# Optimization experiments

Hardware: AMD Instinct MI355X
Metric: run time of the kernel (lower is better)

Reference implementation:

```python
import math
import jax
import jax.numpy as jnp
from jax import lax
import numpy as np

D_MODEL = 1024
BATCH = 16
SEQ = 4096
DEPTH = 4

CHUNK = 64
BLOCK_Q = 128
N_BRANCH = 4
HEAD_DIM = 64
BRANCH_HEADS = 4
BRANCH_WIDTH = BRANCH_HEADS * HEAD_DIM

LRU_WIDTH = BRANCH_WIDTH
LRU_BLOCKS = BRANCH_HEADS
LRU_BLOCK = LRU_WIDTH // LRU_BLOCKS
LRU_C = 8.0
CONV_W = 4
SB_HEADS = BRANCH_HEADS
SB_WIDTH = BRANCH_WIDTH
GDN_HEADS = BRANCH_HEADS
GDN_WIDTH = BRANCH_WIDTH
RW_HEADS = BRANCH_HEADS
RW_WIDTH = BRANCH_WIDTH
W_LORA = 32
A_LORA = 32
G_LORA = 64
RW_LN_EPS = 64e-5
FFN_DIM = 2816
FFN_CONV_W = 3
EPS = 1e-6

LRU_IN = (LRU_WIDTH, LRU_WIDTH)
SB_IN = (SB_WIDTH, SB_WIDTH, SB_WIDTH)
GDN_IN = (GDN_WIDTH, GDN_WIDTH, GDN_WIDTH, GDN_WIDTH, GDN_HEADS, GDN_HEADS)
RW_IN = (RW_WIDTH, RW_WIDTH, RW_WIDTH, W_LORA, A_LORA, G_LORA)
MIXER_IN = (sum(LRU_IN), sum(SB_IN), sum(GDN_IN), sum(RW_IN))
IN_DIM = sum(MIXER_IN)


def _split(t, widths):
    cuts = [int(v) for v in np.cumsum(widths)[:-1]]
    return jnp.split(t, cuts, axis=-1)


def rms_norm(x, g):
    xf = x.astype(jnp.float32)
    y = xf * lax.rsqrt(jnp.mean(xf * xf, axis=-1, keepdims=True) + EPS)
    return (y * g.astype(jnp.float32)).astype(x.dtype)


def l2_normalize(t):
    return t * lax.rsqrt(jnp.sum(t * t, axis=-1, keepdims=True) + EPS)


def causal_depthwise_conv(x, w):
    width, seq = w.shape[0], x.shape[1]
    xp = jnp.pad(x, ((0, 0), (width - 1, 0), (0, 0)))
    return sum(xp[:, j:j + seq] * w[j] for j in range(width))


def token_shift(x):
    return jnp.pad(x, ((0, 0), (1, 0), (0, 0)))[:, :-1]


def rg_lru_branch(p, conv_w, conv_b, w_r, b_r, w_i, b_i, lam):
    bsz, seq, _ = p.shape
    x_in, y_in = _split(p, LRU_IN)
    u = (causal_depthwise_conv(x_in, conv_w) + conv_b).astype(jnp.float32)
    ub = u.reshape(bsz, seq, LRU_BLOCKS, LRU_BLOCK)
    r = jax.nn.sigmoid(jnp.einsum('bsne,nef->bsnf', ub, w_r.astype(jnp.float32)).reshape(bsz, seq, LRU_WIDTH) + b_r)
    i = jax.nn.sigmoid(jnp.einsum('bsne,nef->bsnf', ub, w_i.astype(jnp.float32)).reshape(bsz, seq, LRU_WIDTH) + b_i)
    log_a = -LRU_C * r * jax.nn.softplus(-lam.astype(jnp.float32))
    a = jnp.exp(log_a)
    b = jnp.sqrt(-jnp.expm1(2.0 * log_a)) * (i * u)

    def combine(e1, e2):
        return (e1[0] * e2[0], e2[0] * e1[1] + e2[1])

    _, h = lax.associative_scan(combine, (a, b), axis=1)
    return (h * jax.nn.gelu(y_in.astype(jnp.float32))).astype(p.dtype)


def stick_breaking_branch(p):
    bsz, seq, _ = p.shape
    q, k, v = [t.reshape(bsz, seq, SB_HEADS, HEAD_DIM).astype(jnp.float32) for t in _split(p, SB_IN)]
    scale = HEAD_DIM ** -0.5
    blocks = []
    for blk in range(seq // BLOCK_Q):
        start, end = blk * BLOCK_Q, (blk + 1) * BLOCK_Q
        z = jnp.einsum('bqhd,bshd->bhqs', q[:, start:end], k[:, :end]) * scale
        t_pos = start + jnp.arange(BLOCK_Q)
        s_pos = jnp.arange(end)
        past = s_pos[None, :] < t_pos[:, None]
        neg_log_keep = jnp.where(past, jax.nn.softplus(z), 0.0)
        between = lax.cumsum(neg_log_keep, axis=3, reverse=True) - neg_log_keep
        weight = jnp.where(past, jnp.exp(jax.nn.log_sigmoid(z) - between), 0.0)
        blocks.append(jnp.einsum('bhqs,bshd->bqhd', weight, v[:, :end]))
    return jnp.concatenate(blocks, axis=1).reshape(bsz, seq, SB_WIDTH).astype(p.dtype)


def chunked_gated_delta_rule(q, k, v, g, beta):
    bsz, seq, nh, dk = q.shape
    dv = v.shape[-1]
    nc = seq // CHUNK

    def chunks(t):
        return t.reshape(bsz, nc, CHUNK, nh, t.shape[-1]).transpose(0, 3, 1, 2, 4)

    q, k, v = chunks(q), chunks(k), chunks(v)
    g = g.reshape(bsz, nc, CHUNK, nh).transpose(0, 3, 1, 2)
    beta = beta.reshape(bsz, nc, CHUNK, nh).transpose(0, 3, 1, 2)
    G = jnp.cumsum(g, axis=-1)
    pos = jnp.arange(CHUNK)
    incl = pos[:, None] >= pos[None, :]
    strict = pos[:, None] > pos[None, :]
    decay = jnp.exp(jnp.where(incl, G[..., :, None] - G[..., None, :], -jnp.inf))
    k_beta = k * beta[..., None]
    lower = jnp.where(strict, jnp.einsum('bhnid,bhnjd->bhnij', k_beta, k) * decay, 0.0)
    rhs = jnp.concatenate([v * beta[..., None], k_beta * jnp.exp(G)[..., None]], axis=-1)
    sol = lax.linalg.triangular_solve(lower + jnp.eye(CHUNK, dtype=lower.dtype), rhs,
                                      left_side=True, lower=True, unit_diagonal=True)
    u_intra, w_state = sol[..., :dv], sol[..., dv:]
    qk = jnp.einsum('bhnid,bhnjd->bhnij', q, k) * decay
    q_dec = q * jnp.exp(G)[..., None]
    G_last = G[..., -1:]
    k_dec = k * jnp.exp(G_last - G)[..., None]
    chunk_decay = jnp.exp(G_last[..., 0])

    def step(state, inp):
        u_i, w_i, qk_i, qd_i, kd_i, cd_i = inp
        u = u_i - jnp.einsum('bhik,bhkv->bhiv', w_i, state)
        o = jnp.einsum('bhik,bhkv->bhiv', qd_i, state) + jnp.einsum('bhij,bhjv->bhiv', qk_i, u)
        state = state * cd_i[..., None, None] + jnp.einsum('bhjk,bhjv->bhkv', kd_i, u)
        return state, o

    xs = tuple(jnp.moveaxis(t, 2, 0) for t in (u_intra, w_state, qk, q_dec, k_dec, chunk_decay))
    _, o = lax.scan(step, jnp.zeros((bsz, nh, dk, dv), q.dtype), xs)
    return o.transpose(1, 0, 3, 2, 4).reshape(bsz, seq, nh, dv)


def gated_deltanet_branch(p, conv_w, a_log, dt_bias, norm_g):
    bsz, seq, _ = p.shape
    q, k, v, z, a_in, b_in = _split(p, GDN_IN)
    qkv = jax.nn.silu(causal_depthwise_conv(jnp.concatenate([q, k, v], axis=-1), conv_w)).astype(jnp.float32)

    def heads(t):
        return t.reshape(bsz, seq, GDN_HEADS, HEAD_DIM)

    q, k, v = [heads(t) for t in jnp.split(qkv, 3, axis=-1)]
    q = l2_normalize(q) * (HEAD_DIM ** -0.5)
    k = l2_normalize(k)
    beta = jax.nn.sigmoid(b_in.astype(jnp.float32))
    g = -jnp.exp(a_log.astype(jnp.float32)) * jax.nn.softplus(a_in.astype(jnp.float32) + dt_bias.astype(jnp.float32))
    o = chunked_gated_delta_rule(q, k, v, g, beta)
    o = o * lax.rsqrt(jnp.mean(o * o, axis=-1, keepdims=True) + EPS) * norm_g.astype(jnp.float32)
    o = o * jax.nn.silu(heads(z.astype(jnp.float32)))
    return o.reshape(bsz, seq, GDN_WIDTH).astype(p.dtype)


def rwkv7_scan(r, w, k, v, kk, a):
    bsz, _, nh, hd = r.shape

    def step(state, inp):
        r_t, w_t, k_t, v_t, kk_t, a_t = inp
        sa = jnp.einsum('bhvk,bhk->bhv', state, -kk_t)
        state = (state * w_t[:, :, None, :] + sa[..., None] * (kk_t * a_t)[:, :, None, :]
                 + v_t[..., None] * k_t[:, :, None, :])
        return state, jnp.einsum('bhvk,bhk->bhv', state, r_t)

    xs = tuple(jnp.moveaxis(t, 1, 0) for t in (r, w, k, v, kk, a))
    _, y = lax.scan(step, jnp.zeros((bsz, nh, hd, hd), r.dtype), xs)
    return jnp.moveaxis(y, 0, 1)


def rwkv7_branch(p, mu, w0, w_up, a0, a_up, g_up, k_k, k_a, r_k, ln_g, ln_b):
    bsz, seq, _ = p.shape
    pf = p.astype(jnp.float32)
    pf = pf + (token_shift(pf) - pf) * mu
    r, k, v, xw, xa, xg = _split(pf, RW_IN)
    w_log = -jax.nn.softplus(-(w0 + jnp.tanh(xw) @ w_up)) - 0.5
    decay = jnp.exp(-jnp.exp(w_log))
    a = jax.nn.sigmoid(a0 + xa @ a_up)
    gate = jax.nn.sigmoid(xg) @ g_up

    def heads(t):
        return t.reshape(bsz, seq, RW_HEADS, HEAD_DIM)

    kk = l2_normalize(heads(k * k_k))
    k = k * (1.0 + (a - 1.0) * k_a)
    r_h, k_h, v_h = heads(r), heads(k), heads(v)
    y = rwkv7_scan(r_h, heads(decay), k_h, v_h, kk, heads(a))
    mean = jnp.mean(y, axis=-1, keepdims=True)
    var = jnp.mean(jnp.square(y - mean), axis=-1, keepdims=True)
    y = ((y - mean) * lax.rsqrt(var + RW_LN_EPS)).reshape(bsz, seq, RW_WIDTH) * ln_g + ln_b
    bonus = jnp.sum(r_h * k_h * r_k, axis=-1, keepdims=True) * v_h
    return ((y + bonus.reshape(bsz, seq, RW_WIDTH)) * gate).astype(p.dtype)


def conv_ffn(h, w_gate, w_up, conv_w, w_down):
    a = causal_depthwise_conv(h @ w_gate, conv_w)
    return (jax.nn.gelu(a) * (h @ w_up)) @ w_down


def setup_inputs(seed: int = 0) -> dict:
    key = jax.random.key(seed)
    keys = iter(jax.random.split(key, 64))
    f32 = jnp.float32
    L, D = DEPTH, D_MODEL

    def nrm(shape, scale):
        return jax.random.normal(next(keys), shape, f32) * scale

    def uni(shape, lo, hi):
        return jax.random.uniform(next(keys), shape, f32, lo, hi)

    x = nrm((BATCH, SEQ, D), 1.0)
    c = nrm((BATCH, D), 1.0)
    s = uni((L, LRU_WIDTH), 0.9, 0.999) ** (1.0 / LRU_C)
    lru_lambda = jnp.log(s) - jnp.log1p(-s)
    dt = jnp.exp(uni((L, GDN_HEADS), math.log(1e-3), math.log(1e-1)))
    gdn_dt_bias = dt + jnp.log(-jnp.expm1(-dt))
    return {
        'x': x,
        'c': c,
        'norm1_g': 1.0 + nrm((L, D), 0.02),
        'norm2_g': 1.0 + nrm((L, D), 0.02),
        'final_g': 1.0 + nrm((D,), 0.02),
        'w_ada': nrm((L, D, 6 * D), D ** -0.5),
        'b_ada': nrm((L, 6 * D), 0.02),
        'w_in': nrm((L, D, IN_DIM), D ** -0.5),
        'lru_conv_w': nrm((L, CONV_W, LRU_WIDTH), CONV_W ** -0.5),
        'lru_conv_b': nrm((L, LRU_WIDTH), 0.02),
        'lru_w_r': nrm((L, LRU_BLOCKS, LRU_BLOCK, LRU_BLOCK), LRU_BLOCK ** -0.5),
        'lru_b_r': nrm((L, LRU_WIDTH), 0.02),
        'lru_w_i': nrm((L, LRU_BLOCKS, LRU_BLOCK, LRU_BLOCK), LRU_BLOCK ** -0.5),
        'lru_b_i': nrm((L, LRU_WIDTH), 0.02),
        'lru_lambda': lru_lambda,
        'gdn_conv_w': nrm((L, CONV_W, 3 * GDN_WIDTH), CONV_W ** -0.5),
        'gdn_a_log': jnp.log(uni((L, GDN_HEADS), 1.0, 16.0)),
        'gdn_dt_bias': gdn_dt_bias,
        'gdn_norm_g': 1.0 + nrm((L, HEAD_DIM), 0.02),
        'rw_mu': uni((L, sum(RW_IN)), 0.0, 1.0),
        'rw_w0': uni((L, RW_WIDTH), -6.0, -1.0),
        'rw_w_up': nrm((L, W_LORA, RW_WIDTH), W_LORA ** -0.5),
        'rw_a0': nrm((L, RW_WIDTH), 0.1),
        'rw_a_up': nrm((L, A_LORA, RW_WIDTH), A_LORA ** -0.5),
        'rw_g_up': nrm((L, G_LORA, RW_WIDTH), G_LORA ** -0.5),
        'rw_k_k': 0.85 + nrm((L, RW_WIDTH), 0.05),
        'rw_k_a': 1.0 + nrm((L, RW_WIDTH), 0.05),
        'rw_r_k': nrm((L, RW_HEADS, HEAD_DIM), 0.1),
# ... rest of the reference not shown
```

## Files before the change

kernel.hip:

```cpp
#include <hip/hip_runtime.h>
#include <hip/hip_cooperative_groups.h>
#include <cstdio>
namespace cg = cooperative_groups;

typedef unsigned short bf16_t;
typedef short bf16x8 __attribute__((ext_vector_type(8)));
typedef short s16x4 __attribute__((ext_vector_type(4)));
typedef float f32x4 __attribute__((ext_vector_type(4)));
typedef float f32x16 __attribute__((ext_vector_type(16)));
typedef unsigned u32x4 __attribute__((ext_vector_type(4)));
#define DI __device__ __forceinline__

constexpr int NTOK = 65536, DM = 1024, SEQ = 4096, PSTR = 3328, FFN = 2816, AUS = 5632;
constexpr int C_LRU_X = 0, C_LRU_Y = 256, C_SB_Q = 512, C_SB_K = 768, C_SB_V = 1024;
constexpr int C_GDN_Q = 1280, C_GDN_Z = 2048, C_GDN_A = 2304, C_GDN_B = 2308, C_RW = 2312;
constexpr float EPSF = 1e-6f;
#ifndef MASK
#define MASK 0x1ffff
#endif
#ifndef REP_M1
#define REP_M1 1
#endif
#ifndef REP_M2
#define REP_M2 1
// ... 718 lines not shown
DI void rwkv_post(const Params& p, int l) {
  const bf16_t* P = (const bf16_t*)(p.ws + OFF_P);
  bf16_t* O = (bf16_t*)(p.ws + OFF_O);
  const bf16_t* RG = (const bf16_t*)(p.ws + OFF_L + 3 * GSZ);
  const float* BON = (const float*)(p.ws + OFF_BON);
  const int tid = otid(), lane = tid & 63, wv = tid >> 6;
  const float* mu = p.in[I_RMU] + (size_t)l * 896;
  const int nw = gridDim.x * 8;
  for (int task0 = (obid() * 8 + wv) * 4; task0 < NTOK * 4; task0 += nw * 4) {
    float yv[4], vv[4], gv[4], bv[4];
#pragma unroll
    for (int q = 0; q < 4; ++q) {
      const int task = task0 + q; const size_t tok = task >> 2; const int hd = task & 3, hc = hd * 64 + lane;
      yv[q] = bf2f(O[tok * DM + 768 + hc]);
      const bf16_t cur = P[tok * PSTR + C_RW + 512 + hc];
      const bf16_t prev = (tok % SEQ) ? P[(tok - 1) * PSTR + C_RW + 512 + hc] : (bf16_t)0;
      vv[q] = mixf(cur, prev, mu[512 + hc]);
      gv[q] = bf2f(RG[tok * 256 + hc]); bv[q] = BON[tok * 4 + hd];
    }
#pragma unroll
    for (int q = 0; q < 4; ++q) {
      const int task = task0 + q; const size_t tok = task >> 2; const int hd = task & 3, hc = hd * 64 + lane;
      const float mean = wave_sum(yv[q]) * (1.f / 64.f);
      const float d = yv[q] - mean;
      const float var = wave_sum(d * d) * (1.f / 64.f);
      const float yn = d * rsqrtf(var + 64e-5f) * p.in[I_RLG][l * 256 + hc] + p.in[I_RLB][l * 256 + hc];
      O[tok * DM + 768 + hc] = f2bf((yn + bv[q] * vv[q]) * gv[q]);
    }
  }
}

DI void sb_item(const Params& p, int item, char* smem) {
  const bf16_t* P = (const bf16_t*)(p.ws + OFF_P);
  bf16_t* O = (bf16_t*)(p.ws + OFF_O);
  const int qt = item & 15, hd = (item >> 4) & 3, b = item >> 6;
  const int tid = otid(), lane = tid & 63, wv = tid >> 6, r = lane & 31, h = lane >> 5;
  bf16_t* Vt = (bf16_t*)(smem + wv * 8704);
  const int q0 = qt * 256 + wv * 32;
  const int sq = q0 + r;
  const size_t tokb = (size_t)b * SEQ;
  bf16x8 qf[4];
#pragma unroll
  for (int ks = 0; ks < 4; ++ks) qf[ks] = *(const bf16x8*)(P + (tokb + sq) * PSTR + C_SB_Q + hd * 64 + ks * 16 + h * 8);
  f32x16 accO[2];
#pragma unroll
  for (int i = 0; i < 16; ++i) { accO[0][i] = 0.f; accO[1][i] = 0.f; }
  float Prun = 1.f;
  bf16x8 kf[2][4];
  const int kt0 = (q0 + 31) >> 6;
#define SBKLOAD(kt_) { _Pragma("unroll") for (int m = 0; m < 2; ++m) _Pragma("unroll") for (int ks = 0; ks < 4; ++ks) \
    kf[m][ks] = *(const bf16x8*)(P + (tokb + (kt_) * 64 + 32 * m + r) * PSTR + C_SB_K + hd * 64 + ks * 16 + h * 8); }
  SBKLOAD(kt0);
  for (int kt = kt0; kt >= 0; --kt) {
    const int k0 = kt * 64;
    bf16x8 vr[8];
#pragma unroll
    for (int it = 0; it < 8; ++it) vr[it] = *(const bf16x8*)(P + (tokb + k0 + it * 8 + (lane >> 3)) * PSTR + C_SB_V + hd * 64 + (lane & 7) * 8);
    f32x16 acc[2];
#pragma unroll
    for (int m = 0; m < 2; ++m) {
#pragma unroll
      for (int i = 0; i < 16; ++i) acc[m][i] = 0.f;
#pragma unroll
      for (int ks = 0; ks < 4; ++ks) acc[m] = mfma32(kf[m][ks], qf[ks], acc[m]);
    }
    if (kt > 0) SBKLOAD(kt - 1);
    float om[2][16];
#pragma unroll
    for (int m = 0; m < 2; ++m)
#pragma unroll
      for (int i = 0; i < 16; ++i) {
        const int key = k0 + 32 * m + crow(i, h);
        const float z = fmaxf(acc[m][i] * 0.125f, -80.f);
        const float e = __expf(-z);
        const float sg = __builtin_amdgcn_rcpf(1.f + e);
        const bool valid = key < sq;
        acc[m][i] = valid ? sg : 0.f;
        om[m][i] = valid ? e * sg : 1.f;
      }
    float gp[8];
#pragma unroll
    for (int q = 0; q < 8; ++q) {
      const int m = q >> 2, g = q & 3;
      gp[q] = (om[m][4 * g] * om[m][4 * g + 1]) * (om[m][4 * g + 2] * om[m][4 * g + 3]);
    }
    float run = 1.f;
#pragma unroll
    for (int q = 7; q >= 0; --q) {
      const int m = q >> 2, g = q & 3;
      const float pg = __shfl_xor(gp[q], 32);
      const float f3 = Prun * run * (h == 0 ? pg : 1.f);
      const float f2 = f3 * om[m][4 * g + 3], f1 = f2 * om[m][4 * g + 2], f0 = f1 * om[m][4 * g + 1];
      acc[m][4 * g + 3] *= f3; acc[m][4 * g + 2] *= f2; acc[m][4 * g + 1] *= f1; acc[m][4 * g + 0] *= f0;
      run *= gp[q] * pg;
    }
    Prun *= run;
    __builtin_amdgcn_wave_barrier();
#pragma unroll
    for (int it = 0; it < 8; ++it) {
      const int key = it * 8 + (lane >> 3), chv = lane & 7;
#pragma unroll
      for (int e = 0; e < 8; ++e) Vt[(chv * 8 + e) * 68 + key] = (bf16_t)vr[it][e];
    }
    __builtin_amdgcn_wave_barrier();
#pragma unroll
    for (int m = 0; m < 2; ++m)
#pragma unroll
      for (int s2 = 0; s2 < 2; ++s2) {
        uint4 uu = {pack2(acc[m][8 * s2 + 0], acc[m][8 * s2 + 1]), pack2(acc[m][8 * s2 + 2], acc[m][8 * s2 + 3]),
                    pack2(acc[m][8 * s2 + 4], acc[m][8 * s2 + 5]), pack2(acc[m][8 * s2 + 6], acc[m][8 * s2 + 7])};
        const bf16x8 pb = __builtin_bit_cast(bf16x8, uu);
#pragma unroll
        for (int dt = 0; dt < 2; ++dt) {
          const bf16_t* vp = Vt + (32 * dt + r) * 68 + 32 * m + 16 * s2 + 4 * h;
          s16x4 lo = *(const s16x4*)vp, hi = *(const s16x4*)(vp + 8);
          bf16x8 va = __builtin_shufflevector(lo, hi, 0, 1, 2, 3, 4, 5, 6, 7);
          accO[dt] = mfma32(va, pb, accO[dt]);
        }
      }
    __builtin_amdgcn_wave_barrier();
    if (__ballot(Prun > 1e-37f) == 0ull) break;
  }
#undef SBKLOAD
#pragma unroll
  for (int dt = 0; dt < 2; ++dt)
#pragma unroll
    for (int g = 0; g < 4; ++g) {
      const int d = 32 * dt + 8 * g + 4 * h;
      uint2 o = {pack2(accO[dt][4 * g], accO[dt][4 * g + 1]), pack2(accO[dt][4 * g + 2], accO[dt][4 * g + 3])};
      *(uint2*)(O + (tokb + sq) * DM + 256 + hd * 64 + d) = o;
    }
}

DI int frag_off(int row, int k) {
  const int rt = row >> 4, fr = row & 15, ks = k >> 5, kk = k & 31, hi = kk >> 4, fq = (kk & 15) >> 2, j = (kk & 3) + 4 * hi;
  return ((rt * 2 + ks) * 64 + fq * 16 + fr) * 8 + j;
}
DI int frag_off8(int row, int k0) {
  const int rt = row >> 4, fr = row & 15, ks = k0 >> 5, kk = k0 & 31, hi = kk >> 4, fq = (kk & 15) >> 2;
  return ((rt * 2 + ks) * 64 + fq * 16 + fr) * 8 + 4 * hi;
}
DI void gdn_intra_item(const Params& p, int l, int item, char* smem) {
  const bf16_t* P = (const bf16_t*)(p.ws + OFF_P);
  const int hp = item & 1, c = (item >> 1) & 63, b = item >> 7;
  const int tid = otid(), lane = tid & 63;
  bf16_t* Kb = (bf16_t*)smem;
  bf16_t* Qb = Kb + 2 * 64 * 72;
  bf16_t* Vb = Qb + 2 * 64 * 72;
  float* Lm = (float*)(smem + 3 * 2 * 64 * 72 * 2);
  float* Gs = Lm + 2 * 4096;
  float* Bs = Gs + 128;
  const size_t tok0 = (size_t)b * SEQ + c * 64;
  const float* cw = p.in[I_GCW] + (size_t)l * 4 * 768;
  {
    const int t = tid >> 3, cg = tid & 7;
#pragma unroll 1
    for (int it = 0; it < 6; ++it) {
      const int hh = it / 3, which = it % 3, head = hp * 2 + hh;
      const int ccol = which * 256 + head * 64 + cg * 8;
      float acc[8];
#pragma unroll
      for (int e = 0; e < 8; ++e) acc[e] = 0.f;
#pragma unroll
      for (int j = 0; j < 4; ++j) {
        const int s = c * 64 + t - 3 + j;
        if (s >= 0) {
          bf16x8 xv = *(const bf16x8*)(P + ((size_t)b * SEQ + s) * PSTR + C_GDN_Q + ccol);
          f32x4 wa = *(const f32x4*)(cw + j * 768 + ccol), wb = *(const f32x4*)(cw + j * 768 + ccol + 4);
#pragma unroll
          for (int e = 0; e < 4; ++e) { acc[e] += wa[e] * bf2f((bf16_t)xv[e]); acc[e + 4] += wb[e] * bf2f((bf16_t)xv[e + 4]); }
        }
      }
      float ss = 0.f;
#pragma unroll
      for (int e = 0; e < 8; ++e) { acc[e] = siluf_(acc[e]); ss += acc[e] * acc[e]; }
      ss += __shfl_xor(ss, 1); ss += __shfl_xor(ss, 2); ss += __shfl_xor(ss, 4);
      float sc = 1.f;
      if (which == 0) sc = rsqrtf(ss + EPSF) * 0.125f;
      else if (which == 1) sc = rsqrtf(ss + EPSF);
      uint4 ov = {pack2(acc[0] * sc, acc[1] * sc), pack2(acc[2] * sc, acc[3] * sc), pack2(acc[4] * sc, acc[5] * sc), pack2(acc[6] * sc, acc[7] * sc)};
      bf16_t* dst = (which == 0 ? Qb : (which == 1 ? Kb : Vb)) + (hh * 64 + t) * 72 + cg * 8;
      *(uint4*)dst = ov;
    }
  }
  if (tid < 128) {
    const int hh = tid >> 6, t = lane, head = hp * 2 + hh;
    const float a_in = bf2f(P[(tok0 + t) * PSTR + C_GDN_A + head]);
    const float b_in = bf2f(P[(tok0 + t) * PSTR + C_GDN_B + head]);
    const float beta = sigmoidf_(b_in);
    float g = -__expf(p.in[I_GAL][l * 4 + head]) * softplusf_(a_in + p.in[I_GDT][l * 4 + head]);
#pragma unroll
    for (int d = 1; d < 64; d <<= 1) { float v = __shfl_up(g, d); if (lane >= d) g += v; }
    Gs[hh * 64 + t] = g; Bs[hh * 64 + t] = beta;
  }
  __syncthreads();
  const int hh = tid >> 8, lt = tid & 255, head = hp * 2 + hh;
  const size_t ih = ((size_t)(b * 4 + head)) * 64 + c;
  bf16_t* GW = (bf16_t*)(p.ws + OFF_G) + ih * 4096;
  bf16_t* GQD = (bf16_t*)(p.ws + OFF_G + GSZ) + ih * 4096;
  bf16_t* GQK = (bf16_t*)(p.ws + OFF_G + 2 * GSZ) + ih * 4096;
  bf16_t* GKD = (bf16_t*)(p.ws + OFF_G + 3 * GSZ) + ih * 4096;
  bf16_t* GU = (bf16_t*)(p.ws + OFF_G + 4 * GSZ) + ih * 4096;
  float* GCD = (float*)(p.ws + OFF_GCD);
  const float* Gh = Gs + hh * 64; const float* Bh = Bs + hh * 64;
  {
    const int wq = (tid >> 6) & 3, ti = wq >> 1, tj = wq & 1, r = lane & 31, h = lane >> 5;
    f32x16 akk, aqk;
#pragma unroll
    for (int i = 0; i < 16; ++i) { akk[i] = 0.f; aqk[i] = 0.f; }
    if (ti >= tj) {
#pragma unroll
      for (int ks = 0; ks < 4; ++ks) {
        bf16x8 ka = *(const bf16x8*)(Kb + (hh * 64 + 32 * ti + r) * 72 + ks * 16 + h * 8);
        bf16x8 qa = *(const bf16x8*)(Qb + (hh * 64 + 32 * ti + r) * 72 + ks * 16 + h * 8);
        bf16x8 kb = *(const bf16x8*)(Kb + (hh * 64 + 32 * tj + r) * 72 + ks * 16 + h * 8);
        akk = mfma32(ka, kb, akk);
        aqk = mfma32(qa, kb, aqk);
      }
    }
    const int j = 32 * tj + r;
    const float Gj = Gh[j];
#pragma unroll
    for (int i_ = 0; i_ < 16; ++i_) {
      const int i = 32 * ti + crow(i_, h);
      const float dec = (i >= j) ? __expf(Gh[i] - Gj) : 0.f;
      Lm[hh * 4096 + i * 64 + j] = (i > j) ? Bh[i] * akk[i_] * dec : 0.f;
      GQK[frag_off(i, j)] = f2bf((i >= j) ? aqk[i_] * dec : 0.f);
    }
  }
  __syncthreads();
  if (lt < 128) {
    const int cc = lt;
    float x[64];
    if (cc < 64) {
#pragma unroll
      for (int i = 0; i < 64; ++i) x[i] = bf2f(Vb[(hh * 64 + i) * 72 + cc]) * Bh[i];
    } else {
#pragma unroll
      for (int i = 0; i < 64; ++i) x[i] = bf2f(Kb[(hh * 64 + i) * 72 + cc - 64]) * Bh[i] * __expf(Gh[i]);
    }
    const float* Lh = Lm + hh * 4096;
#pragma unroll
    for (int i = 1; i < 64; ++i) {
      float s = x[i];
#pragma unroll
      for (int j4 = 0; j4 < (i + 3) / 4; ++j4) {
        const f32x4 lv = *(const f32x4*)(Lh + i * 64 + j4 * 4);
#pragma unroll
        for (int e = 0; e < 4; ++e) if (j4 * 4 + e < i) s -= lv[e] * x[j4 * 4 + e];
      }
      x[i] = s;
    }
    if (cc < 64) {
      const int split = cc >> 4, fr = cc & 15;
#pragma unroll
      for (int i4 = 0; i4 < 16; ++i4) {
        uint2 ov = {pack2(x[4 * i4], x[4 * i4 + 1]), pack2(x[4 * i4 + 2], x[4 * i4 + 3])};
        *(uint2*)(GU + ((split * 4 + (i4 >> 2)) * 64 + (i4 & 3) * 16 + fr) * 4) = ov;
      }
    } else {
#pragma unroll
      for (int i = 0; i < 64; ++i) GW[frag_off(i, cc - 64)] = f2bf(x[i]);
    }
  } else {
    const int q_ = lt - 128;
    const float Glast = Gh[63];
#pragma unroll
    for (int i = 0; i < 4; ++i) {
      const int q = q_ + 128 * i; const int pos = q >> 3, kc = q & 7;
      bf16x8 qv = *(const bf16x8*)(Qb + (hh * 64 + pos) * 72 + kc * 8);
      const float eg = __expf(Gh[pos]);
      uint4 ov = {pack2(bf2f((bf16_t)qv[0]) * eg, bf2f((bf16_t)qv[1]) * eg), pack2(bf2f((bf16_t)qv[2]) * eg, bf2f((bf16_t)qv[3]) * eg),
                  pack2(bf2f((bf16_t)qv[4]) * eg, bf2f((bf16_t)qv[5]) * eg), pack2(bf2f((bf16_t)qv[6]) * eg, bf2f((bf16_t)qv[7]) * eg)};
      { const int fo = frag_off8(pos, kc * 8); uint2 o0 = {ov.x, ov.y}, o1 = {ov.z, ov.w}; *(uint2*)(GQD + fo) = o0; *(uint2*)(GQD + fo + 128) = o1; }
    }
#pragma unroll
    for (int i = 0; i < 4; ++i) {
      const int q = q_ + 128 * i; const int k = q >> 3, pc = q & 7;
      float o[8];
#pragma unroll
      for (int e = 0; e < 8; ++e) { const int pos = pc * 8 + e; o[e] = bf2f(Kb[(hh * 64 + pos) * 72 + k]) * __expf(Glast - Gh[pos]); }
      uint4 ov = {pack2(o[0], o[1]), pack2(o[2], o[3]), pack2(o[4], o[5]), pack2(o[6], o[7])};
      { const int fo = frag_off8(k, pc * 8); uint2 o0 = {ov.x, ov.y}, o1 = {ov.z, ov.w}; *(uint2*)(GKD + fo) = o0; *(uint2*)(GKD + fo + 128) = o1; }
    }
    if (q_ == 0) GCD[ih] = __expf(Glast);
  }
}

DI void gdn_rec_item(const Params& p, int l, int b, int head, char* smem) {
  const bf16_t* P = (const bf16_t*)(p.ws + OFF_P);
  bf16_t* O = (bf16_t*)(p.ws + OFF_O);
  float* SS = (float*)(smem + 81920);
  const int tid = otid(), lane = tid & 63, wv = tid >> 6, fr = lane & 15, fq = lane >> 4;
  const int split = wv & 3;
  const bool active = wv < 4;
  const float ng = p.in[I_GNG][l * 64 + split * 16 + fr];
  const float* GCD = (const float*)(p.ws + OFF_GCD);
  const size_t ih0 = ((size_t)(b * 4 + head)) * 64;
  f32x4 S[4];
#pragma unroll
  for (int kt = 0; kt < 4; ++kt) S[kt] = (f32x4){0.f, 0.f, 0.f, 0.f};
  u32x4 lr[10];
#pragma unroll
  for (int i = 0; i < 10; ++i) lr[i] = (u32x4){0u, 0u, 0u, 0u};
  const int lq = (wv & 3) * 64 + lane;
#define GLOADC(c_)                                                                              \
  {                                                                                             \
    _Pragma("unroll") for (int i = 0; i < 10; ++i) {                                            \
      const int q_ = lq + 256 * i; const int a_ = q_ >> 9, o_ = q_ & 511;                       \
      lr[i] = *(const u32x4*)((const bf16_t*)(p.ws + OFF_G + (size_t)a_ * GSZ) + (ih0 + (c_)) * 4096 + o_ * 8); \
    }                                                                                           \
  }
#define LSTORE(buf_)                                                                            \
  {                                                                                             \
    _Pragma("unroll") for (int i = 0; i < 10; ++i) {                                            \
      const int q_ = lq + 256 * i;                                                              \
      *(u32x4*)(smem + (buf_) * 40960 + q_ * 16) = lr[i];                                       \
    }                                                                                           \
  }
#define BAR_LDS() { asm volatile("s_waitcnt lgkmcnt(0)" ::: "memory"); __builtin_amdgcn_s_barrier(); asm volatile("" ::: "memory"); }
  float cdn = 0.f;
  if (!active) { GLOADC(0); LSTORE(0); GLOADC(1); }
  else cdn = GCD[ih0];
  BAR_LDS();
#pragma unroll 1
  for (int c = 0; c < 64; ++c) {
    f32x4 acco[4];
    if (active) {
      const char* bufp = smem + (c & 1) * 40960;
      const float cd = cdn;
      if (c + 1 < 64) cdn = GCD[ih0 + c + 1];
      float zr[16];
#pragma unroll
      for (int rt = 0; rt < 4; ++rt)
#pragma unroll
        for (int j = 0; j < 4; ++j) {
          const size_t tok = (size_t)b * SEQ + c * 64 + 16 * rt + 4 * fq + j;
          zr[rt * 4 + j] = bf2f(P[tok * PSTR + C_GDN_Z + head * 64 + split * 16 + fr]);
        }
      bf16x8 bS[2];
#pragma unroll
      for (int ks = 0; ks < 2; ++ks) {
        uint4 uu = {pack2(S[2 * ks][0], S[2 * ks][1]), pack2(S[2 * ks][2], S[2 * ks][3]), pack2(S[2 * ks + 1][0], S[2 * ks + 1][1]), pack2(S[2 * ks + 1][2], S[2 * ks + 1][3])};
        bS[ks] = __builtin_bit_cast(bf16x8, uu);
      }
      f32x4 u[4];
#pragma unroll
      for (int rt = 0; rt < 4; ++rt) {
        f32x4 aw = {0.f, 0.f, 0.f, 0.f};
        acco[rt] = (f32x4){0.f, 0.f, 0.f, 0.f};
#pragma unroll
        for (int ks = 0; ks < 2; ++ks) {
          const bf16x8 wa = *(const bf16x8*)(bufp + ((rt * 2 + ks) * 64 + lane) * 16);
          const bf16x8 qa = *(const bf16x8*)(bufp + 8192 + ((rt * 2 + ks) * 64 + lane) * 16);
          aw = mfma16(wa, bS[ks], aw); acco[rt] = mfma16(qa, bS[ks], acco[rt]);
        }
        const s16x4 uv = *(const s16x4*)(bufp + 32768 + ((split * 4 + rt) * 64 + lane) * 8);
#pragma unroll
        for (int j = 0; j < 4; ++j) u[rt][j] = bf2f((bf16_t)uv[j]) - aw[j];
      }
      bf16x8 bU[2];
#pragma unroll
      for (int ks = 0; ks < 2; ++ks) {
        uint4 uu = {pack2(u[2 * ks][0], u[2 * ks][1]), pack2(u[2 * ks][2], u[2 * ks][3]), pack2(u[2 * ks + 1][0], u[2 * ks + 1][1]), pack2(u[2 * ks + 1][2], u[2 * ks + 1][3])};
        bU[ks] = __builtin_bit_cast(bf16x8, uu);
      }
#pragma unroll
      for (int rt = 0; rt < 4; ++rt) {
        f32x4 sn = S[rt] * cd;
#pragma unroll
        for (int ks = 0; ks < 2; ++ks) {
          const bf16x8 qa = *(const bf16x8*)(bufp + 16384 + ((rt * 2 + ks) * 64 + lane) * 16);
          const bf16x8 ka = *(const bf16x8*)(bufp + 24576 + ((rt * 2 + ks) * 64 + lane) * 16);
          acco[rt] = mfma16(qa, bU[ks], acco[rt]); sn = mfma16(ka, bU[ks], sn);
        }
        S[rt] = sn;
      }
#pragma unroll
      for (int rt = 0; rt < 4; ++rt)
#pragma unroll
        for (int j = 0; j < 4; ++j) {
          float s = acco[rt][j] * acco[rt][j];
          s += __shfl_xor(s, 1); s += __shfl_xor(s, 2); s += __shfl_xor(s, 4); s += __shfl_xor(s, 8);
          if (fr == 0) SS[(c & 1) * 256 + split * 64 + 16 * rt + 4 * fq + j] = s;
        }
      BAR_LDS();
      const float* ssb = SS + (c & 1) * 256;
#pragma unroll
      for (int rt = 0; rt < 4; ++rt)
#pragma unroll
        for (int j = 0; j < 4; ++j) {
          const int pos = 16 * rt + 4 * fq + j;
          const float tot = ssb[pos] + ssb[64 + pos] + ssb[128 + pos] + ssb[192 + pos];
          const float rn = rsqrtf(tot * (1.f / 64.f) + EPSF);
          const size_t tok = (size_t)b * SEQ + c * 64 + pos;
          O[tok * DM + 512 + head * 64 + split * 16 + fr] = f2bf(acco[rt][j] * rn * ng * siluf_(zr[rt * 4 + j]));
        }
    } else {
      if (c + 1 < 64) LSTORE((c + 1) & 1);
      if (c + 2 < 64) GLOADC(c + 2);
      BAR_LDS();
    }
  }
#undef GLOADC
#undef LSTORE
#undef BAR_LDS
}

DI void lru_item(const Params& p, int l, int item, char* smem, const int mode) {
  const bf16_t* P = (const bf16_t*)(p.ws + OFF_P);
  bf16_t* O = (bf16_t*)(p.ws + OFF_O);
  float* CA = (float*)(p.ws + OFF_LCA);
  float* CH = (float*)(p.ws + OFF_LCH);
  bf16_t* XS = (bf16_t*)smem;
  float* U = (float*)(smem + 34816);
  float* XC = (float*)(smem + 34816 + 65536);
  const int b = item >> 6, ct = item & 63;
  const int tid = otid(), sc = tid >> 8, c = tid & 255;
  for (int i = 0; i < 5; ++i) {
    const int q = tid + NTHR * i;
    if (q < 67 * 32) {
      const int row = q >> 5, cc = q & 31;
      const int s = ct * 64 - 3 + row;
      uint4 v = {0u, 0u, 0u, 0u};
      if (s >= 0) v = *(const uint4*)(P + ((size_t)b * SEQ + s) * PSTR + C_LRU_X + cc * 8);
      *(uint4*)(XS + row * 256 + cc * 8) = v;
    }
  }
  float carry = 0.f;
  if (mode == 1) {
    float A = 1.f, hh = 0.f;
    const float* ca = CA + ((size_t)b * 128 + sc * ct) * 256 + c;
    const float* chp = CH + ((size_t)b * 128 + sc * ct) * 256 + c;
    int k = 0;
    for (; k + 8 <= ct; k += 8) {
      float av[8], hv[8];
#pragma unroll
      for (int e = 0; e < 8; ++e) { av[e] = ca[(size_t)(k + e) * 256]; hv[e] = chp[(size_t)(k + e) * 256]; }
#pragma unroll
      for (int e = 0; e < 8; ++e) { hh = av[e] * hh + hv[e]; A *= av[e]; }
    }
    for (; k < ct; ++k) { const float a_ = ca[(size_t)k * 256], h_ = chp[(size_t)k * 256]; hh = a_ * hh + h_; A *= a_; }
    XC[(sc * 256 + c) * 2] = A; XC[(sc * 256 + c) * 2 + 1] = hh;
  }
  __syncthreads();
  if (mode == 1) {
    const float h0 = XC[c * 2 + 1], A1 = XC[(256 + c) * 2], h1 = XC[(256 + c) * 2 + 1];
    carry = A1 * h0 + h1;
    if (sc == 1) carry = CA[((size_t)b * 128 + 2 * ct) * 256 + c] * carry + CH[((size_t)b * 128 + 2 * ct) * 256 + c];
  }
  {
    const float cb = p.in[I_LCB][l * 256 + c];
    const float c0 = p.in[I_LCW][(l * 4 + 0) * 256 + c], c1 = p.in[I_LCW][(l * 4 + 1) * 256 + c],
                c2 = p.in[I_LCW][(l * 4 + 2) * 256 + c], c3 = p.in[I_LCW][(l * 4 + 3) * 256 + c];
    for (int t = sc * 32; t < sc * 32 + 32; ++t)
      U[t * 256 + c] = cb + c0 * bf2f(XS[t * 256 + c]) + c1 * bf2f(XS[(t + 1) * 256 + c]) + c2 * bf2f(XS[(t + 2) * 256 + c]) + c3 * bf2f(XS[(t + 3) * 256 + c]);
  }
  __syncthreads();
  {
    const int n = c >> 6, f = c & 63;
    float wr[64], wi[64];
    {
      const float* wrp = p.in[I_LWR] + (((size_t)l * 4 + n) * 64) * 64 + f;
      const float* wip = p.in[I_LWI] + (((size_t)l * 4 + n) * 64) * 64 + f;
      asm volatile("" : "+v"(wrp), "+v"(wip));
#pragma unroll
      for (int e = 0; e < 64; ++e) { wr[e] = wrp[e * 64]; wi[e] = wip[e * 64]; }
    }
    const float br = p.in[I_LBR][l * 256 + c], bi = p.in[I_LBI][l * 256 + c];
    const float lamsp = softplusf_(-p.in[I_LLAM][l * 256 + c]);
    float hl = carry, ac = 1.f;
    for (int t = sc * 32; t < sc * 32 + 32; ++t) {
      float ar = br, ai = bi;
#pragma unroll
      for (int e4 = 0; e4 < 16; ++e4) {
        const f32x4 uu = *(const f32x4*)(U + t * 256 + n * 64 + e4 * 4);
#pragma unroll
        for (int e = 0; e < 4; ++e) { ar += uu[e] * wr[e4 * 4 + e]; ai += uu[e] * wi[e4 * 4 + e]; }
      }
      const float rg = sigmoidf_(ar), ig = sigmoidf_(ai);
      const float la = -8.f * rg * lamsp;
      const float a = __expf(la);
      const float bb = sqrtf(fmaxf(0.f, 1.f - __expf(2.f * la))) * (ig * U[t * 256 + c]);
      hl = a * hl + bb; ac *= a;
      if (mode == 1) {
        const size_t tok = (size_t)b * SEQ + ct * 64 + t;
        const float y = bf2f(P[tok * PSTR + C_LRU_Y + c]);
        O[tok * DM + c] = f2bf(hl * geluf_(y));
      }
    }
    if (mode == 0) {
      const int ck = ct * 2 + sc;
      CA[((size_t)b * 128 + ck) * 256 + c] = ac; CH[((size_t)b * 128 + ck) * 256 + c] = hl;
    }
  }
}


#define XB_TMO      128
#define XB_XCNT(j)  (256  + 64 * (j))
#define XB_XSUB(j)  (1280 + 64 * (j))
#define XB_XGEN(j)  (2304 + 64 * (j))
#define XB_TOP      3328
#define XB_TOPGEN   3392
#define XCD_BAR_WORDS 3456
#define XB_SPIN_CAP (1u << 18)
#define XLAS __attribute__((address_space(3)))
DI unsigned xb_ld(unsigned* p)              { return __hip_atomic_load(p, __ATOMIC_RELAXED, __HIP_MEMORY_SCOPE_AGENT); }
DI unsigned xb_add(unsigned* p, unsigned v) { return __hip_atomic_fetch_add(p, v, __ATOMIC_RELAXED, __HIP_MEMORY_SCOPE_AGENT); }
DI unsigned xb_xcc_id() { return (unsigned)__builtin_amdgcn_s_getreg((3 << 11) | 20) & 0xFu; }
#define XB_SPIN(cond, bar) do { unsigned _sp = 0; while (cond) { __builtin_amdgcn_s_sleep(1); \
    if ((++_sp & 255u) == 0u) { if (xb_ld(&(bar)[XB_TMO])) break; if (_sp > XB_SPIN_CAP) { atomicAdd(&(bar)[XB_TMO], 1u); break; } } } } while (0)
struct XcdBarrier { unsigned* bar; unsigned x; volatile XLAS unsigned* st; };
DI XcdBarrier xcd_barrier_post(unsigned* bar, volatile XLAS unsigned* st) {
  XcdBarrier b; b.bar = bar; b.x = xb_xcc_id(); b.st = st;
  if (threadIdx.x == 0) (void)xb_add(&bar[XB_XCNT(b.x)], 1u);
  return b;
}
DI void xcd_barrier_complete(unsigned* bar, unsigned x, unsigned& nloc, unsigned& nx) {
  const unsigned G = gridDim.x * gridDim.y * gridDim.z;
  unsigned sum, cnt, mine, sp = 0u;
  for (;;) {
    sum = 0u; cnt = 0u; mine = 0u;
#pragma unroll
    for (unsigned j = 0; j < 16; ++j) { const unsigned c = xb_ld(&bar[XB_XCNT(j)]); sum += c; cnt += (c > 0u) ? 1u : 0u; mine = (j == x) ? c : mine; }
    if (sum == G) break;
    __builtin_amdgcn_s_sleep(1);
    if ((++sp & 255u) == 0u) { if (xb_ld(&bar[XB_TMO])) break; if (sp > XB_SPIN_CAP) { atomicAdd(&bar[XB_TMO], 1u); break; } }
  }
  nloc = mine > 0u ? mine : 1u; nx = cnt > 0u ? cnt : 1u;
}
DI void xcd_barrier(const XcdBarrier& b) {
  asm volatile("s_waitcnt vmcnt(0)" ::: "memory");
  __syncthreads();
  if (threadIdx.x == 0) {
    unsigned* bar = b.bar;
    __builtin_amdgcn_s_waitcnt(0);
    unsigned nloc = b.st[0], nx = b.st[1];
    if (nloc == 0u) { xcd_barrier_complete(bar, b.x, nloc, nx); b.st[0] = nloc; b.st[1] = nx; }
    const unsigned old = xb_add(&bar[XB_XSUB(b.x)], 1u);
    const unsigned gen = old / nloc;
    if (old + 1u == (gen + 1u) * nloc) {
      __builtin_amdgcn_fence(__ATOMIC_RELEASE, "agent");
      asm volatile("s_waitcnt vmcnt(0)" ::: "memory");
      const unsigned og = xb_add(&bar[XB_TOP], 1u);
      const unsigned tg = og / nx;
      if (og + 1u == (tg + 1u) * nx) xb_add(&bar[XB_TOPGEN], 1u);
      else XB_SPIN(xb_ld(&bar[XB_TOPGEN]) == tg, bar);
      __builtin_amdgcn_fence(__ATOMIC_ACQUIRE, "agent");
      xb_add(&bar[XB_XGEN(b.x)], 1u);
      asm volatile("s_waitcnt vmcnt(0)" ::: "memory");
    } else {
      XB_SPIN(xb_ld(&bar[XB_XGEN(b.x)]) == gen, bar);
      __builtin_amdgcn_fence(__ATOMIC_ACQUIRE, "agent");
      asm volatile("s_waitcnt vmcnt(0)" ::: "memory");
    }
  }
  __syncthreads();
}

__global__ void __launch_bounds__(NTHR) mega(Params p) {
  extern __shared__ __attribute__((aligned(16))) char smem[];
  cg::grid_group grid = cg::this_grid();
  const int tid = threadIdx.x;
  bf16_t* H = (bf16_t*)(p.ws + OFF_H);
  bf16_t* PB = (bf16_t*)(p.ws + OFF_P);
  PG_LAS unsigned char* lds = (PG_LAS unsigned char*)smem;
  volatile XLAS unsigned* xst = (volatile XLAS unsigned*)(smem + 131072);
  if (tid < 2) xst[tid] = 0u;
  __syncthreads();
  const XcdBarrier xb = xcd_barrier_post((unsigned*)(p.ws + OFF_BAR), xst);

  for (int rep = 0; rep < REP_MISC; ++rep) {
  if (MASK & 1) phase_mod(p, smem);
  grid.sync();
  }
  for (int l = 0; l < 4; ++l) {
    const float* xcur = (l == 0) ? p.in[I_X] : p.out;
    for (int rep = 0; rep < REP_MISC; ++rep) {
    if (MASK & 2) phase_convert(p, l, smem);
    if (MASK & 4) phase_norm(p, xcur, p.in[I_N1G] + l * 1024, l, 1024, 0, H, nullptr);
    xcd_barrier(xb);
    }
    for (int rep = 0; rep < REP_G; ++rep) {
    if (MASK & 8) { pg::Order<1> S; S.init(NTOK, PSTR, gridDim.x, blockIdx.x); pg::EpiBf16<0> E{PB, PSTR, nullptr};
      pg::gemm_phase(lds, H, DM, (const bf16_t*)(p.ws + OFF_WIN), 1024, S, E); }
    xcd_barrier(xb);
    }
    for (int rep = 0; rep < REP_M1; ++rep) {
    for (int it = blockIdx.x; it < 5120; it += gridDim.x) {
      if (it < 2048) { if (MASK & 32) gdn_intra_item(p, l, it, smem); }
      else if (it < 3072) { }
      else if (it < 4096) { if (MASK & 128) lru_item(p, l, it - 3072, smem, 0); }
      else { if (MASK & 16) rw_prep_item(p, l, it - 4096, smem); }
      __syncthreads();
    }
    xcd_barrier(xb);
    }
    for (int rep = 0; rep < REP_M2; ++rep) {
    if (blockIdx.x < 128) {
      if (MASK & 16) rwkv_scan_item(p, l, blockIdx.x >> 3, (blockIdx.x >> 1) & 3, blockIdx.x & 1, smem);
    } else {
      if (blockIdx.x < 192) { if (MASK & 256) gdn_rec_item(p, l, (blockIdx.x - 128) >> 2, (blockIdx.x - 128) & 3, smem); }
      unsigned* ctr = (unsigned*)(p.ws + OFF_CTR) + l * 4 + rep;
      volatile int* slot = (volatile int*)(smem + 110016);
      for (;;) {
        __syncthreads();
        if (tid == 0) *slot = (int)atomicAdd(ctr, 1u);
        __syncthreads();
        const int it = *slot;
        if (it >= 2048) break;
        if (it < 1024) { if (MASK & 64) sb_item(p, it, smem); }
        else { if (MASK & 512) lru_item(p, l, it - 1024, smem, 1); }
      }
    }
    xcd_barrier(xb);
    }
    for (int rep = 0; rep < REP_G; ++rep) {
    for (int half = 0; half < 2; ++half) {
      bf16_t* BH = (bf16_t*)(p.ws + OFF_P + 134217728);
      if (half == 0 && rep == 0) { if (MASK & 16) rwkv_post(p, l); xcd_barrier(xb); }
      if (MASK & 1024) { pg::Order<1> S; S.init(NTOK / 2, 4096, gridDim.x, blockIdx.x, 0, 0, 2, 512); pg::EpiBf16<0> E{BH, 4096, nullptr};
        pg::gemm_phase(lds, (const bf16_t*)(p.ws + OFF_O) + (size_t)half * 32768 * DM, DM, (const bf16_t*)(p.ws + OFF_WBR), 256, S, E); }
      xcd_barrier(xb);
      if (MASK & 1024) { pg::Order<4> S; S.init(NTOK / 2, 1024, gridDim.x, blockIdx.x, 0, 2097152); pg::EpiGateMix E{PB + (size_t)half * 32768 * DM, (float*)(p.ws + OFF_G), BH, p.in[I_BGATE] + (size_t)l * 4096};
        pg::gemm_phase(lds, H + (size_t)half * 32768 * DM, DM, (const bf16_t*)(p.ws + OFF_WG), 1024, S, E); }
      xcd_barrier(xb);
    }
    }
    if (MASK & 2048) { pg::Order<1> S; S.init(NTOK, 1024, gridDim.x, blockIdx.x); pg::EpiResid E{xcur, p.out, (const float*)(p.ws + OFF_MODP), p.in[I_BADA], l, 2048};
      pg::gemm_phase(lds, PB, DM, (const bf16_t*)(p.ws + OFF_WO), 1024, S, E); }
    xcd_barrier(xb);
    for (int rep = 0; rep < REP_MISC; ++rep) {
    if (MASK & 4096) phase_norm(p, p.out, p.in[I_N2G] + l * 1024, l, 4096, 3072, H, nullptr);
    xcd_barrier(xb);
    }
    for (int rep = 0; rep < REP_G; ++rep) {
    if (MASK & 8192) { pg::Order<1> S; S.init(NTOK, FFN, gridDim.x, blockIdx.x); pg::EpiBf16<0> E{PB, FFN, nullptr};
      pg::gemm_phase(lds, H, DM, (const bf16_t*)(p.ws + OFF_WF), 1024, S, E); }
    xcd_barrier(xb);
    if (MASK & 8192) { pg::Order<1> S; S.init(NTOK, FFN, gridDim.x, blockIdx.x); pg::EpiFfnAct E{PB + (size_t)NTOK * FFN, PB, p.in[I_FCW] + (size_t)l * 3 * FFN};
      pg::gemm_phase(lds, H, DM, (const bf16_t*)(p.ws + OFF_WF) + (size_t)FFN * 1024, 1024, S, E); }
    xcd_barrier(xb);
    }
    if (MASK & 32768) { pg::Order<1> S; S.init(NTOK, 1024, gridDim.x, blockIdx.x); pg::EpiResid E{p.out, p.out, (const float*)(p.ws + OFF_MODP), p.in[I_BADA], l, 5120};
      pg::gemm_phase(lds, PB + (size_t)NTOK * FFN, FFN, (const bf16_t*)(p.ws + OFF_WD), FFN, S, E); }
    xcd_barrier(xb);
  }
  if (MASK & 65536) phase_norm(p, p.out, p.in[I_FG], 0, 0, 0, nullptr, p.out);
}
// ... 22 lines not shown
```

Baseline: 20.71 ms.

## Move RG-LRU gate projections to MFMA and stage GDN conv weights in LDS

The RG-LRU item no longer does its per-timestep 64-wide gate dot products on scalar FMAs with 128 weight registers per thread. It stores the conv output as bf16 in LDS and computes the recurrence and input gates with 32x32 MFMA against bf16-packed weight fragments. The sequential scan is restructured into 4-step segments combined across lanes with shuffles, and the carry-in prefix is likewise split across lane halves. Separately, the GDN intra-chunk item copies the depthwise conv weights into LDS once and partially unrolls its load loop. The costs are bf16 rounding of the gate inputs and weights, plus more complex scan bookkeeping.

```diff
diff --git a/kernel.hip b/kernel.hip
--- a/kernel.hip
+++ b/kernel.hip
@@ -894,9 +894,16 @@
   float* Bs = Gs + 128;
   const size_t tok0 = (size_t)b * SEQ + c * 64;
   const float* cw = p.in[I_GCW] + (size_t)l * 4 * 768;
+  float* CW = Bs + 128;
+  for (int e = tid; e < 6 * 4 * 64; e += NTHR) {
+    const int blk = e >> 8, j = (e >> 6) & 3, col = e & 63;
+    const int hh_ = blk / 3, which_ = blk % 3;
+    CW[e] = cw[j * 768 + which_ * 256 + (hp * 2 + hh_) * 64 + col];
+  }
+  __syncthreads();
   {
     const int t = tid >> 3, cg = tid & 7;
-#pragma unroll 1
+#pragma unroll 3
     for (int it = 0; it < 6; ++it) {
       const int hh = it / 3, which = it % 3, head = hp * 2 + hh;
       const int ccol = which * 256 + head * 64 + cg * 8;
@@ -908,7 +915,7 @@
         const int s = c * 64 + t - 3 + j;
         if (s >= 0) {
           bf16x8 xv = *(const bf16x8*)(P + ((size_t)b * SEQ + s) * PSTR + C_GDN_Q + ccol);
-          f32x4 wa = *(const f32x4*)(cw + j * 768 + ccol), wb = *(const f32x4*)(cw + j * 768 + ccol + 4);
+          f32x4 wa = *(const f32x4*)(CW + (it * 4 + j) * 64 + cg * 8), wb = *(const f32x4*)(CW + (it * 4 + j) * 64 + cg * 8 + 4);
 #pragma unroll
           for (int e = 0; e < 4; ++e) { acc[e] += wa[e] * bf2f((bf16_t)xv[e]); acc[e + 4] += wb[e] * bf2f((bf16_t)xv[e + 4]); }
         }
@@ -1155,10 +1162,9 @@
   float* CA = (float*)(p.ws + OFF_LCA);
   float* CH = (float*)(p.ws + OFF_LCH);
   bf16_t* XS = (bf16_t*)smem;
-  float* U = (float*)(smem + 34816);
-  float* XC = (float*)(smem + 34816 + 65536);
+  bf16_t* UB = (bf16_t*)(smem + 34816);
   const int b = item >> 6, ct = item & 63;
-  const int tid = otid(), sc = tid >> 8, c = tid & 255;
+  const int tid = otid(), lane = tid & 63, wv = tid >> 6, r = lane & 31, h = lane >> 5, n = wv & 3, mi = wv >> 2;
   for (int i = 0; i < 5; ++i) {
     const int q = tid + NTHR * i;
     if (q < 67 * 32) {
@@ -1169,75 +1175,120 @@
       *(uint4*)(XS + row * 256 + cc * 8) = v;
     }
   }
-  float carry = 0.f;
-  if (mode == 1) {
-    float A = 1.f, hh = 0.f;
-    const float* ca = CA + ((size_t)b * 128 + sc * ct) * 256 + c;
-    const float* chp = CH + ((size_t)b * 128 + sc * ct) * 256 + c;
-    int k = 0;
-    for (; k + 8 <= ct; k += 8) {
-      float av[8], hv[8];
-#pragma unroll
-      for (int e = 0; e < 8; ++e) { av[e] = ca[(size_t)(k + e) * 256]; hv[e] = chp[(size_t)(k + e) * 256]; }
-#pragma unroll
-      for (int e = 0; e < 8; ++e) { hh = av[e] * hh + hv[e]; A *= av[e]; }
-    }
-    for (; k < ct; ++k) { const float a_ = ca[(size_t)k * 256], h_ = chp[(size_t)k * 256]; hh = a_ * hh + h_; A *= a_; }
-    XC[(sc * 256 + c) * 2] = A; XC[(sc * 256 + c) * 2 + 1] = hh;
+  bf16x8 bwr[2][4], bwi[2][4];
+  {
+    const float* wrp = p.in[I_LWR] + (((size_t)l * 4 + n) * 64) * 64 + r;
+    const float* wip = p.in[I_LWI] + (((size_t)l * 4 + n) * 64) * 64 + r;
+    asm volatile("" : "+v"(wrp), "+v"(wip));
+#pragma unroll
+    for (int ni = 0; ni < 2; ++ni)
+#pragma unroll
+      for (int ks = 0; ks < 4; ++ks) {
+        unsigned ur[4], ui[4];
+#pragma unroll
+        for (int j2 = 0; j2 < 4; ++j2) {
+          const int e = 16 * ks + 8 * h + 2 * j2;
+          ur[j2] = pack2(wrp[e * 64 + 32 * ni], wrp[(e + 1) * 64 + 32 * ni]);
+          ui[j2] = pack2(wip[e * 64 + 32 * ni], wip[(e + 1) * 64 + 32 * ni]);
+        }
+        uint4 t1 = {ur[0], ur[1], ur[2], ur[3]}, t2 = {ui[0], ui[1], ui[2], ui[3]};
+        bwr[ni][ks] = __builtin_bit_cast(bf16x8, t1); bwi[ni][ks] = __builtin_bit_cast(bf16x8, t2);
+      }
   }
   __syncthreads();
-  if (mode == 1) {
-    const float h0 = XC[c * 2 + 1], A1 = XC[(256 + c) * 2], h1 = XC[(256 + c) * 2 + 1];
-    carry = A1 * h0 + h1;
-    if (sc == 1) carry = CA[((size_t)b * 128 + 2 * ct) * 256 + c] * carry + CH[((size_t)b * 128 + 2 * ct) * 256 + c];
-  }
   {
+    const int sc = tid >> 8, c = tid & 255;
     const float cb = p.in[I_LCB][l * 256 + c];
     const float c0 = p.in[I_LCW][(l * 4 + 0) * 256 + c], c1 = p.in[I_LCW][(l * 4 + 1) * 256 + c],
                 c2 = p.in[I_LCW][(l * 4 + 2) * 256 + c], c3 = p.in[I_LCW][(l * 4 + 3) * 256 + c];
     for (int t = sc * 32; t < sc * 32 + 32; ++t)
-      U[t * 256 + c] = cb + c0 * bf2f(XS[t * 256 + c]) + c1 * bf2f(XS[(t + 1) * 256 + c]) + c2 * bf2f(XS[(t + 2) * 256 + c]) + c3 * bf2f(XS[(t + 3) * 256 + c]);
+      UB[t * 264 + c] = f2bf(cb + c0 * bf2f(XS[t * 256 + c]) + c1 * bf2f(XS[(t + 1) * 256 + c]) + c2 * bf2f(XS[(t + 2) * 256 + c]) + c3 * bf2f(XS[(t + 3) * 256 + c]));
   }
   __syncthreads();
-  {
-    const int n = c >> 6, f = c & 63;
-    float wr[64], wi[64];
-    {
-      const float* wrp = p.in[I_LWR] + (((size_t)l * 4 + n) * 64) * 64 + f;
-      const float* wip = p.in[I_LWI] + (((size_t)l * 4 + n) * 64) * 64 + f;
-      asm volatile("" : "+v"(wrp), "+v"(wip));
-#pragma unroll
-      for (int e = 0; e < 64; ++e) { wr[e] = wrp[e * 64]; wi[e] = wip[e * 64]; }
-    }
-    const float br = p.in[I_LBR][l * 256 + c], bi = p.in[I_LBI][l * 256 + c];
+  f32x16 ar[2], ai[2];
+#pragma unroll
+  for (int ni = 0; ni < 2; ++ni)
+#pragma unroll
+    for (int i = 0; i < 16; ++i) { ar[ni][i] = 0.f; ai[ni][i] = 0.f; }
+#pragma unroll
+  for (int ks = 0; ks < 4; ++ks) {
+    const bf16x8 au = *(const bf16x8*)(UB + (32 * mi + r) * 264 + n * 64 + 16 * ks + 8 * h);
+#pragma unroll
+    for (int ni = 0; ni < 2; ++ni) { ar[ni] = mfma32(au, bwr[ni][ks], ar[ni]); ai[ni] = mfma32(au, bwi[ni][ks], ai[ni]); }
+  }
+  const int ck = ct * 2 + mi;
+#pragma unroll
+  for (int ni = 0; ni < 2; ++ni) {
+    const int c = n * 64 + 32 * ni + r;
+    const float brc = p.in[I_LBR][l * 256 + c], bic = p.in[I_LBI][l * 256 + c];
     const float lamsp = softplusf_(-p.in[I_LLAM][l * 256 + c]);
-    float hl = carry, ac = 1.f;
-    for (int t = sc * 32; t < sc * 32 + 32; ++t) {
-      float ar = br, ai = bi;
-#pragma unroll
-      for (int e4 = 0; e4 < 16; ++e4) {
-        const f32x4 uu = *(const f32x4*)(U + t * 256 + n * 64 + e4 * 4);
-#pragma unroll
-        for (int e = 0; e < 4; ++e) { ar += uu[e] * wr[e4 * 4 + e]; ai += uu[e] * wi[e4 * 4 + e]; }
-      }
-      const float rg = sigmoidf_(ar), ig = sigmoidf_(ai);
+    float av[16], bv[16];
+#pragma unroll
+    for (int i = 0; i < 16; ++i) {
+      const int tl = 32 * mi + crow(i, h);
+      const float u = bf2f(UB[tl * 264 + c]);
+      const float rg = sigmoidf_(ar[ni][i] + brc), ig = sigmoidf_(ai[ni][i] + bic);
       const float la = -8.f * rg * lamsp;
-      const float a = __expf(la);
-      const float bb = sqrtf(fmaxf(0.f, 1.f - __expf(2.f * la))) * (ig * U[t * 256 + c]);
-      hl = a * hl + bb; ac *= a;
-      if (mode == 1) {
-        const size_t tok = (size_t)b * SEQ + ct * 64 + t;
-        const float y = bf2f(P[tok * PSTR + C_LRU_Y + c]);
-        O[tok * DM + c] = f2bf(hl * geluf_(y));
-      }
+      av[i] = __expf(la);
+      bv[i] = sqrtf(fmaxf(0.f, 1.f - __expf(2.f * la))) * (ig * u);
+    }
+    float GA[4], GB[4], PA[4], PB[4];
+#pragma unroll
+    for (int q = 0; q < 4; ++q) {
+      float A = 1.f, hh = 0.f;
+#pragma unroll
+      for (int e = 0; e < 4; ++e) { hh = av[4 * q + e] * hh + bv[4 * q + e]; A *= av[4 * q + e]; }
+      GA[q] = A; GB[q] = hh;
+      PA[q] = __shfl_xor(A, 32); PB[q] = __shfl_xor(hh, 32);
+    }
+    float cin = 0.f;
+    if (mode == 1) {
+      const int lo = h ? (ck >> 1) : 0, hi = h ? ck : (ck >> 1);
+      float A = 1.f, hh = 0.f;
+      const float* ca = CA + ((size_t)b * 128) * 256 + c;
+      const float* chp = CH + ((size_t)b * 128) * 256 + c;
+      int k = lo;
+      for (; k + 8 <= hi; k += 8) {
+        float a8[8], h8[8];
+#pragma unroll
+        for (int e = 0; e < 8; ++e) { a8[e] = ca[(size_t)(k + e) * 256]; h8[e] = chp[(size_t)(k + e) * 256]; }
+#pragma unroll
+        for (int e = 0; e < 8; ++e) { hh = a8[e] * hh + h8[e]; A *= a8[e]; }
+      }
+      for (; k < hi; ++k) { const float a_ = ca[(size_t)k * 256], h_ = chp[(size_t)k * 256]; hh = a_ * hh + h_; A *= a_; }
+      const float pAx = __shfl_xor(A, 32), pHx = __shfl_xor(hh, 32);
+      cin = h ? (A * pHx + hh) : (pAx * hh + pHx);
+    }
+    float cg = cin, Ap = 1.f, myc[4];
+#pragma unroll
+    for (int q = 0; q < 4; ++q) {
+      const float Ae = h ? PA[q] : GA[q], Be = h ? PB[q] : GB[q];
+      const float Ao = h ? GA[q] : PA[q], Bo = h ? GB[q] : PB[q];
+      const float c_even = cg;
+      cg = Ae * cg + Be;
+      const float c_odd = cg;
+      cg = Ao * cg + Bo;
+      myc[q] = h ? c_odd : c_even;
+      Ap *= Ae * Ao;
     }
     if (mode == 0) {
-      const int ck = ct * 2 + sc;
-      CA[((size_t)b * 128 + ck) * 256 + c] = ac; CH[((size_t)b * 128 + ck) * 256 + c] = hl;
-    }
-  }
-}
-
+      if (h == 0) { CA[((size_t)b * 128 + ck) * 256 + c] = Ap; CH[((size_t)b * 128 + ck) * 256 + c] = cg; }
+    } else {
+#pragma unroll
+      for (int q = 0; q < 4; ++q) {
+        float hh = myc[q];
+#pragma unroll
+        for (int e = 0; e < 4; ++e) {
+          const int i = 4 * q + e;
+          hh = av[i] * hh + bv[i];
+          const size_t tok = (size_t)b * SEQ + ct * 64 + 32 * mi + crow(i, h);
+          const float y = bf2f(P[tok * PSTR + C_LRU_Y + c]);
+          O[tok * DM + c] = f2bf(hh * geluf_(y));
+        }
+      }
+    }
+  }
+}
 
 #define XB_TMO      128
 #define XB_XCNT(j)  (256  + 64 * (j))
```

Result: no change. 20.38 ms (-1.6%).
